# Performance work log

Hardware: AMD Instinct MI355X
Metric: run time of the kernel (lower is better)

## Reference

```python
import jax, jax.numpy as jnp
from jax import lax

D_MODEL = 1024
BATCH = 4
SEQ = 8192
DEPTH = 2

PLE_DIM = 256
NSA_HEADS = 8
NSA_HEAD_DIM = 64
NSA_GROUPS = 2
NSA_Q_PER_GROUP = NSA_HEADS // NSA_GROUPS
CMP_BLOCK = 32
CMP_STRIDE = 16
CMP_HIDDEN = 4 * NSA_HEAD_DIM
SLC_BLOCK = 64
N_SELECT = 16
WINDOW = 512
Q_BLOCK = 128
RET_HEADS = 4
RET_HEAD_DIM = 128
RET_CHUNK = 128
ROPE_BASE = 10000.0
D_FF = 4 * D_MODEL
EPS = 1e-6
MASK_VALUE = -1e30
FORCE_SCORE = 1e4

NSA_Q_W = NSA_HEADS * NSA_HEAD_DIM
NSA_KV_W = NSA_GROUPS * NSA_HEAD_DIM
NSA_GATE_W = 3 * NSA_HEADS
RET_W = RET_HEADS * RET_HEAD_DIM
IN_SPLITS = (NSA_Q_W, NSA_KV_W, NSA_KV_W, NSA_KV_W, NSA_KV_W, NSA_KV_W, NSA_KV_W, NSA_GATE_W,
             RET_W, RET_W, RET_W, RET_W, D_MODEL, D_MODEL)
D_IN = sum(IN_SPLITS)


def split_cols(z, sizes):
    out = []
    off = 0
    for s in sizes:
        out.append(z[..., off:off + s])
        off += s
    return out


def rmsnorm(x, g):
    xf = x.astype(jnp.float32)
    y = xf * lax.rsqrt(jnp.mean(xf * xf, axis=-1, keepdims=True) + EPS)
    return (y * g.astype(jnp.float32)).astype(x.dtype)


def rms_noaffine(x):
    xf = x.astype(jnp.float32)
    return xf * lax.rsqrt(jnp.mean(xf * xf, axis=-1, keepdims=True) + EPS)


def masked_softmax(s, mask):
    s = jnp.where(mask, s, MASK_VALUE)
    m = jnp.max(s, axis=-1, keepdims=True)
    e = jnp.exp(s - m) * mask
    return e / jnp.maximum(jnp.sum(e, axis=-1, keepdims=True), 1e-30)


def rope(x, pos):
    half = x.shape[-1] // 2
    inv = ROPE_BASE ** (-jnp.arange(half, dtype=jnp.float32) / half)
    ang = pos[:, None] * inv[None, :]
    cos = jnp.cos(ang)[:, None, :]
    sin = jnp.sin(ang)[:, None, :]
    x1 = x[..., :half].astype(jnp.float32)
    x2 = x[..., half:].astype(jnp.float32)
    return jnp.concatenate([x1 * cos - x2 * sin, x1 * sin + x2 * cos], axis=-1)


def nsa_mixer(q_in, kc_in, vc_in, ks_in, vs_in, kw_in, vw_in, gate_logits,
              qn_g, kn_g, pos_k, pos_v, w1_k, w2_k, w1_v, w2_v):
    B, S = q_in.shape[:2]
    G, Hg, dh = NSA_GROUPS, NSA_Q_PER_GROUP, NSA_HEAD_DIM
    dtype = q_in.dtype
    scale = dh ** -0.5
    q = rmsnorm(q_in.reshape(B, S, G, Hg, dh).transpose(0, 2, 3, 1, 4), qn_g)

    def kv_heads(z):
        return z.reshape(B, S, G, dh).transpose(0, 2, 1, 3)

    k_c, v_c = kv_heads(kc_in), kv_heads(vc_in)
    k_s, v_s = rmsnorm(kv_heads(ks_in), kn_g), kv_heads(vs_in)
    k_w, v_w = rmsnorm(kv_heads(kw_in), kn_g), kv_heads(vw_in)
    gates = jax.nn.sigmoid(gate_logits.astype(jnp.float32)).reshape(B, S, 3, G, Hg).transpose(0, 3, 4, 1, 2)

    nc = S // CMP_STRIDE
    starts = jnp.arange(nc) * CMP_STRIDE
    idx = jnp.minimum(starts[:, None] + jnp.arange(CMP_BLOCK)[None, :], S - 1)
    cmp_end = starts + CMP_BLOCK - 1

    def compress(z, pos, w1, w2):
        zb = (z[:, :, idx] + pos).reshape(B, G, nc, CMP_BLOCK * dh)
        return jax.nn.gelu(zb @ w1) @ w2

    k_cmp = rmsnorm(compress(k_c, pos_k, w1_k, w2_k), kn_g)
    v_cmp = compress(v_c, pos_v, w1_v, w2_v)

    ns = S // SLC_BLOCK
    n_sel = min(N_SELECT, ns)
    ratio = SLC_BLOCK // CMP_STRIDE
    k_blk = k_s.reshape(B, G, ns, SLC_BLOCK, dh)
    v_blk = v_s.reshape(B, G, ns, SLC_BLOCK, dh)
    b_ix = jnp.arange(B)[:, None, None, None]
    g_ix = jnp.arange(G)[None, :, None, None]

    pad = ((0, 0), (0, 0), (WINDOW, 0), (0, 0))
    k_w_pad = jnp.pad(k_w, pad)
    v_w_pad = jnp.pad(v_w, pad)

    def query_block(c):
        q0 = c * Q_BLOCK
        qc = lax.dynamic_slice_in_dim(q, q0, Q_BLOCK, axis=3)
        gc = lax.dynamic_slice_in_dim(gates, q0, Q_BLOCK, axis=3)
        t = q0 + jnp.arange(Q_BLOCK)

        s = jnp.einsum('bghqd,bgnd->bghqn', qc, k_cmp).astype(jnp.float32) * scale
        p_cmp = masked_softmax(s, cmp_end[None, :] <= t[:, None])
        o_cmp = jnp.einsum('bghqn,bgnd->bghqd', p_cmp.astype(dtype), v_cmp)

        imp = jnp.sum(p_cmp, axis=2).reshape(B, G, Q_BLOCK, ns, ratio)
        imp_blk = jnp.sum(imp, axis=-1) + jnp.pad(imp[..., :-1, -1], ((0, 0), (0, 0), (0, 0), (1, 0)))
        blk = jnp.arange(ns)[None, :]
        cur = (t // SLC_BLOCK)[:, None]
        forced = (blk == 0) | (blk == cur) | (blk == cur - 1)
        score = jnp.where(forced, FORCE_SCORE, imp_blk)
        score = jnp.where(blk > cur, MASK_VALUE, score)
        _, sel = lax.top_k(score, n_sel)
        ks = k_blk[b_ix, g_ix, sel]
        vs = v_blk[b_ix, g_ix, sel]
        kpos = sel[..., None] * SLC_BLOCK + jnp.arange(SLC_BLOCK)
        smask = (kpos <= t[:, None, None]).reshape(B, G, Q_BLOCK, n_sel * SLC_BLOCK)[:, :, None]
        s = jnp.einsum('bghqd,bgqnkd->bghqnk', qc, ks).astype(jnp.float32) * scale
        p_slc = masked_softmax(s.reshape(B, G, Hg, Q_BLOCK, n_sel * SLC_BLOCK), smask)
        o_slc = jnp.einsum('bghqnk,bgqnkd->bghqd',
                           p_slc.reshape(B, G, Hg, Q_BLOCK, n_sel, SLC_BLOCK).astype(dtype), vs)

        kw = lax.dynamic_slice_in_dim(k_w_pad, q0, Q_BLOCK + WINDOW, axis=2)
        vw = lax.dynamic_slice_in_dim(v_w_pad, q0, Q_BLOCK + WINDOW, axis=2)
        wpos = q0 - WINDOW + jnp.arange(Q_BLOCK + WINDOW)
        dist = t[:, None] - wpos[None, :]
        wmask = (dist >= 0) & (dist < WINDOW) & (wpos[None, :] >= 0)
        s = jnp.einsum('bghqd,bgkd->bghqk', qc, kw).astype(jnp.float32) * scale
        p_win = masked_softmax(s, wmask)
        o_win = jnp.einsum('bghqk,bgkd->bghqd', p_win.astype(dtype), vw)

        return gc[..., 0:1] * o_cmp + gc[..., 1:2] * o_slc + gc[..., 2:3] * o_win

    out = lax.map(query_block, jnp.arange(S // Q_BLOCK))
    return out.transpose(1, 0, 4, 2, 3, 5).reshape(B, S, NSA_Q_W).astype(dtype)


def retention(q_in, k_in, v_in, g_in):
    B, S = q_in.shape[:2]
    H, dk, C = RET_HEADS, RET_HEAD_DIM, RET_CHUNK
    dtype = q_in.dtype
    pos = jnp.arange(S, dtype=jnp.float32)
    q = rope(q_in.reshape(B, S, H, dk), pos)
    k = rope(k_in.reshape(B, S, H, dk), pos) * (dk ** -0.5)
    v = v_in.reshape(B, S, H, dk).astype(jnp.float32)
    nch = S // C

    def chunks(z):
        return z.reshape(B, nch, C, H, dk).transpose(0, 3, 1, 2, 4)

    qc, kc, vc = chunks(q), chunks(k), chunks(v)
    gamma = 1.0 - 2.0 ** (-5.0 - jnp.arange(H, dtype=jnp.float32))
    lg = jnp.log(gamma)
    n = jnp.arange(C, dtype=jnp.float32)
    diff = n[:, None] - n[None, :]
    decay = jnp.where(diff >= 0, jnp.exp(lg[:, None, None] * jnp.maximum(diff, 0.0)), 0.0)
    xi = jnp.exp(lg[:, None] * (n + 1.0))[None, :, None, :, None]
    zeta = jnp.exp(lg[:, None] * (C - 1.0 - n))[None, :, None, :, None]
    g_chunk = jnp.exp(lg * C)[None, :, None, None]

    inner = jnp.einsum('bhcnd,bhcmd->bhcnm', qc, kc) * decay[None, :, None]
    inner = jnp.einsum('bhcnm,bhcme->bhcne', inner, vc)
    kv = jnp.einsum('bhcmd,bhcme->cbhde', kc * zeta, vc)

    def step(R, kv_c):
        return g_chunk * R + kv_c, R

    _, R_prev = lax.scan(step, jnp.zeros((B, H, dk, dk), jnp.float32), kv)
    cross = jnp.einsum('bhcnd,cbhde->bhcne', qc * xi, R_prev)
    y = rms_noaffine(inner + cross)
    y = y.transpose(0, 2, 3, 1, 4).reshape(B, S, RET_W)
    return (jax.nn.silu(g_in.astype(jnp.float32)) * y).astype(dtype)


def setup_inputs(seed: int = 0) -> dict:
    key = jax.random.key(seed)
    ks = jax.random.split(key, 21)
    f32 = jnp.float32

    def nrm(k, shape, scale):
        return jax.random.normal(k, shape, f32) * scale

    def gain(k, shape):
        return 1.0 + 0.1 * jax.random.normal(k, shape, f32)

    dh = NSA_HEAD_DIM
    return {
        "x": nrm(ks[0], (BATCH, SEQ, D_MODEL), 1.0),
        "p": nrm(ks[1], (DEPTH, BATCH, SEQ, PLE_DIM), 1.0),
        "norm_mix": gain(ks[2], (DEPTH, D_MODEL)),
        "w_in": nrm(ks[3], (DEPTH, D_MODEL, D_IN), D_MODEL ** -0.5),
        "nsa_q_norm": gain(ks[4], (DEPTH, dh)),
        "nsa_k_norm": gain(ks[5], (DEPTH, dh)),
        "cmp_pos_k": nrm(ks[6], (DEPTH, CMP_BLOCK, dh), 0.1),
        "cmp_pos_v": nrm(ks[7], (DEPTH, CMP_BLOCK, dh), 0.1),
        "cmp_w1_k": nrm(ks[8], (DEPTH, CMP_BLOCK * dh, CMP_HIDDEN), (CMP_BLOCK * dh) ** -0.5),
        "cmp_w2_k": nrm(ks[9], (DEPTH, CMP_HIDDEN, dh), CMP_HIDDEN ** -0.5),
        "cmp_w1_v": nrm(ks[10], (DEPTH, CMP_BLOCK * dh, CMP_HIDDEN), (CMP_BLOCK * dh) ** -0.5),
        "cmp_w2_v": nrm(ks[11], (DEPTH, CMP_HIDDEN, dh), CMP_HIDDEN ** -0.5),
        "w_up_nsa": nrm(ks[12], (DEPTH, NSA_Q_W, D_MODEL), NSA_Q_W ** -0.5),
        "w_up_ret": nrm(ks[13], (DEPTH, RET_W, D_MODEL), RET_W ** -0.5),
        "w_out": nrm(ks[14], (DEPTH, D_MODEL, D_MODEL), D_MODEL ** -0.5),
        "norm_mlp": gain(ks[15], (DEPTH, D_MODEL)),
        "w_ff1": nrm(ks[16], (DEPTH, D_MODEL, D_FF), D_MODEL ** -0.5),
        "w_ff2": nrm(ks[17], (DEPTH, D_FF, D_MODEL), D_FF ** -0.5),
        "norm_ple": gain(ks[18], (DEPTH, D_MODEL)),
        "w_ple": nrm(ks[19], (DEPTH, PLE_DIM, D_MODEL), PLE_DIM ** -0.5),
        "w_ple_gate": nrm(ks[20], (DEPTH, D_MODEL, D_MODEL), D_MODEL ** -0.5),
    }


def reference(x, p, norm_mix, w_in, nsa_q_norm, nsa_k_norm, cmp_pos_k, cmp_pos_v,
              cmp_w1_k, cmp_w2_k, cmp_w1_v, cmp_w2_v, w_up_nsa, w_up_ret, w_out,
              norm_mlp, w_ff1, w_ff2, norm_ple, w_ple, w_ple_gate):
    for i in range(DEPTH):
        h = rmsnorm(x, norm_mix[i])
        z = h @ w_in[i]
        (q_a, kc, vc, ks_, vs_, kw, vw, g_nsa, rq, rk, rv, rg, merge_a, merge_b) = split_cols(z, IN_SPLITS)
        y_a = nsa_mixer(q_a, kc, vc, ks_, vs_, kw, vw, g_nsa, nsa_q_norm[i], nsa_k_norm[i],
                        cmp_pos_k[i], cmp_pos_v[i], cmp_w1_k[i], cmp_w2_k[i], cmp_w1_v[i], cmp_w2_v[i]) @ w_up_nsa[i]
        y_b = retention(rq, rk, rv, rg) @ w_up_ret[i]
        mix = jax.nn.sigmoid(merge_a) * y_a + jax.nn.sigmoid(merge_b) * y_b
        x = x + mix @ w_out[i]
        h = rmsnorm(x, norm_mlp[i])
        x = x + jnp.square(jax.nn.relu(h @ w_ff1[i])) @ w_ff2[i]
        gate = jax.nn.sigmoid(rmsnorm(x, norm_ple[i]) @ w_ple_gate[i])
        x = x + gate * (p[i] @ w_ple[i])
    return x
```

## Files before the change

### kernel.hip

```cpp
#include <hip/hip_runtime.h>
#include <hip/hip_cooperative_groups.h>
#include <cstdio>
#include <cstdint>
namespace cg = cooperative_groups;

typedef __attribute__((ext_vector_type(8))) short bf16x8;
typedef __attribute__((ext_vector_type(4))) float f32x4;
typedef unsigned short bf16_t;
typedef __attribute__((ext_vector_type(4))) unsigned u32x4;
#define DI __device__ __forceinline__

#define T_TOK 32768
#define SEQ 8192
#define DM 1024
#define ZS 5400
#define C_Q 0
#define C_KC 512
#define C_VC 640
#define C_KS 768
#define C_VS 896
#define C_KW 1024
#define C_VW 1152
#define C_GT 1280
#define C_RQ 1304
// ... 22 lines not shown
#define O_BIAS 41156608ull
#define O_HID 41160704ull
#define O_KCMP 45355008ull
#define O_VCMPT 45879296ull
#define O_VST 46403584ull
#define O_VWT 54857728ull
#define O_RVT 63311872ull
#define O_KZT 97128448ull
#define O_Z 130945024ull
#define O_ONSA 484839424ull
#define O_BAR 518393856ull
#define BAR_BYTES 13824
#define O_KVD 518407680ull
#define O_RP 535184896ull
#define WS_NEED 536233472ull

struct Params {
  const float* x; const float* p; const float* norm_mix; const float* w_in;
  const float* nsa_q_norm; const float* nsa_k_norm; const float* cmp_pos_k; const float* cmp_pos_v;
  const float* cmp_w1_k; const float* cmp_w2_k; const float* cmp_w1_v; const float* cmp_w2_v;
  const float* w_up_nsa; const float* w_up_ret; const float* w_out; const float* norm_mlp;
  const float* w_ff1; const float* w_ff2; const float* norm_ple; const float* w_ple; const float* w_ple_gate;
  float* out; char* ws;
};

DI unsigned pack2(float a, float b) {
  typedef __attribute__((ext_vector_type(2))) __bf16 bf2;
  typedef __attribute__((ext_vector_type(2))) float f2;
  f2 v = {a, b};
  bf2 r = __builtin_convertvector(v, bf2);
// ... 5 lines not shown
DI float bfhi(unsigned u) { return __uint_as_float(u & 0xffff0000u); }
DI float shx(float v, int mask, int lane) {
  return __int_as_float(__builtin_amdgcn_ds_bpermute((lane ^ mask) << 2, __float_as_int(v)));
}
DI uint32_t shxu(uint32_t v, int mask, int lane) {
  return (uint32_t)__builtin_amdgcn_ds_bpermute((lane ^ mask) << 2, (int)v);
}
DI float shfrom(float v, int srclane) {
  return __int_as_float(__builtin_amdgcn_ds_bpermute(srclane << 2, __float_as_int(v)));
}
DI float wave_sum(float v, int lane) {
#pragma unroll
  for (int o = 32; o > 0; o >>= 1) v += shx(v, o, lane);
  return v;
}
DI int TID() { int t = threadIdx.x; asm volatile("" : "+v"(t)); return t; }
DI float sigmoidf(float x) { return 1.f / (1.f + __expf(-x)); }
DI f32x4 mfma16(bf16x8 a, bf16x8 b, f32x4 c) { return __builtin_amdgcn_mfma_f32_16x16x32_bf16(a, b, c, 0, 0, 0); }
DI bf16x8 mk8(unsigned a, unsigned b, unsigned c, unsigned d) {
  uint4 u = make_uint4(a, b, c, d);
  return __builtin_bit_cast(bf16x8, u);
}

template <class AP, class BP>
DI void g_load(u32x4 (&ra)[4], u32x4 (&rb)[4], const AP& ap, const BP& bp, int kb, int lrow, int lch) {
#pragma unroll
  for (int i = 0; i < 4; ++i) {
    ra[i] = *(const u32x4*)(ap(lrow + 32 * i, kb) + lch * 8);
    rb[i] = *(const u32x4*)(bp(lrow + 32 * i, kb) + lch * 8);
  }
}
// ... 163 lines not shown
    if (n < N) {
      const float* s = W + (size_t)(k8 * 8) * N + n;
      float v0 = s[0], v1 = s[(size_t)N], v2 = s[(size_t)2 * N], v3 = s[(size_t)3 * N];
      float v4 = s[(size_t)4 * N], v5 = s[(size_t)5 * N], v6 = s[(size_t)6 * N], v7 = s[(size_t)7 * N];
      if (gk) {
        const float* gp = gk + k8 * 8;
        v0 *= gp[0]; v1 *= gp[1]; v2 *= gp[2]; v3 *= gp[3]; v4 *= gp[4]; v5 *= gp[5]; v6 *= gp[6]; v7 *= gp[7];
      }
      o = make_uint4(pack2(v0, v1), pack2(v2, v3), pack2(v4, v5), pack2(v6, v7));
    }
    *(uint4*)(Wt + (size_t)n * K + k8 * 8) = o;
  }
}

DI void phase0(const Params& p, const int L) {
  const int gtid = blockIdx.x * 256 + TID();
  const int gthreads = gridDim.x * 256;
  bf16_t* wl = (bf16_t*)(p.ws + O_WT);
  convert_wt(p.w_in + (size_t)L * 1024 * 5400, wl + W_IN, 1024, 5400, NPAD_IN, gtid, gthreads);
  convert_wt(p.cmp_w1_k + (size_t)L * 2048 * 256, wl + W_C1K, 2048, 256, 256, gtid, gthreads);
  convert_wt(p.cmp_w1_v + (size_t)L * 2048 * 256, wl + W_C1V, 2048, 256, 256, gtid, gthreads);
  convert_wt(p.w_up_nsa + (size_t)L * 512 * 1024, wl + W_UPA, 512, 1024, 1024, gtid, gthreads);
  convert_wt(p.w_up_ret + (size_t)L * 512 * 1024, wl + W_UPR, 512, 1024, 1024, gtid, gthreads);
  convert_wt(p.w_out + (size_t)L * 1024 * 1024, wl + W_OUT, 1024, 1024, 1024, gtid, gthreads);
  convert_wt(p.w_ff1 + (size_t)L * 1024 * 4096, wl + W_FF1, 1024, 4096, 4096, gtid, gthreads, p.norm_mlp + L * DM);
  convert_wt(p.w_ff2 + (size_t)L * 4096 * 1024, wl + W_FF2, 4096, 1024, 1024, gtid, gthreads);
  convert_wt(p.w_ple + (size_t)L * 256 * 1024, wl + W_PLE, 256, 1024, 1024, gtid, gthreads);
  convert_wt(p.w_ple_gate + (size_t)L * 1024 * 1024, wl + W_PG, 1024, 1024, 1024, gtid, gthreads, p.norm_ple + L * DM);
  if (L == 0) {
    float2* rope = (float2*)(p.ws + O_ROPE);
    for (int idx = gtid; idx < SEQ * 64; idx += gthreads) {
      int pos = idx >> 6, j = idx & 63;
      float inv = exp2f(-(float)j * (13.287712379549449f / 64.f));
      float ang = (float)pos * inv;
      double rev = (double)ang * 0.15915494309189535;
      rev -= rint(rev);
      float fr = (float)rev;
      rope[idx] = make_float2(__builtin_amdgcn_cosf(fr), __builtin_amdgcn_sinf(fr));
    }
  }
  float* part = (float*)(p.ws + O_HID);
  {
    const int n = gtid & 255;
    for (int item = (int)blockIdx.x; item < 128; item += (int)gridDim.x) {
      const int kv = item >> 6, kc = item & 63;
      const float* pos = (kv ? p.cmp_pos_v : p.cmp_pos_k) + L * 2048 + kc * 32;
      const float* w1 = (kv ? p.cmp_w1_v : p.cmp_w1_k) + (size_t)L * 2048 * 256 + (size_t)kc * 32 * 256;
      float a = 0.f;
#pragma unroll 8
      for (int k = 0; k < 32; ++k) a += pos[k] * w1[(size_t)k * 256 + n];
      part[item * 256 + n] = a;
    }
  }
}

DI void norm_phase(const float* xin, const float* g, bf16_t* h) {
  const int tid_ = TID();
  const int lane = tid_ & 63;
  const int gw = (blockIdx.x * 256 + tid_) >> 6;
  const int nw = gridDim.x * 4;
  float4 gv[4];
#pragma unroll
  for (int i = 0; i < 4; ++i) gv[i] = ((const float4*)g)[i * 64 + lane];
  for (int row = gw; row < T_TOK; row += nw) {
    const float4* xr = (const float4*)(xin + (size_t)row * DM);
    float4 v[4];
    float ss = 0.f;
#pragma unroll
    for (int i = 0; i < 4; ++i) {
      v[i] = xr[i * 64 + lane];
      ss += v[i].x * v[i].x + v[i].y * v[i].y + v[i].z * v[i].z + v[i].w * v[i].w;
    }
    ss = wave_sum(ss, lane);
    float rs = rsqrtf(ss * (1.f / 1024.f) + 1e-6f);
    uint2* hr = (uint2*)(h + (size_t)row * DM);
#pragma unroll
    for (int i = 0; i < 4; ++i) {
      uint2 o;
      o.x = pack2(v[i].x * rs * gv[i].x, v[i].y * rs * gv[i].y);
      o.y = pack2(v[i].z * rs * gv[i].z, v[i].w * rs * gv[i].w);
      hr[i * 64 + lane] = o;
    }
  }
}

DI void post_z(const Params& p, int layer) {
  const int tid_ = TID();
  const int lane = tid_ & 63;
  const int gw = (blockIdx.x * 256 + tid_) >> 6;
  const int nw = gridDim.x * 4;
  bf16_t* z = (bf16_t*)(p.ws + O_Z);
  bf16_t* vsT = (bf16_t*)(p.ws + O_VST);
  bf16_t* vwT = (bf16_t*)(p.ws + O_VWT);
  bf16_t* rvT = (bf16_t*)(p.ws + O_RVT);
  bf16_t* kzT = (bf16_t*)(p.ws + O_KZT);
  const float2* rope = (const float2*)(p.ws + O_ROPE);
  const float* qn = p.nsa_q_norm + layer * 64;
  const float* kn = p.nsa_k_norm + layer * 64;
  {
    const float* part = (const float*)(p.ws + O_HID);
    float* bias = (float*)(p.ws + O_BIAS);
    const int idx = blockIdx.x * 256 + tid_;
    if (idx < 512) {
      const int kv = idx >> 8, n = idx & 255;
      float a = 0.f;
      for (int kc = 0; kc < 64; ++kc) a += part[(kv * 64 + kc) * 256 + n];
      bias[idx] = a;
    }
  }
  for (int item = gw; item < 1024 * 36; item += nw) {
    const int tc = item / 36, slab = item - tc * 36;
    const int tok0 = tc * 32;
    const int b = tok0 >> 13, spos = tok0 & 8191;
    bf16_t* zr = z + (size_t)tok0 * ZS;
    if (slab >= 32) {
      const int s4 = slab - 32, kv = s4 >> 1, gi = s4 & 1;
      const int colbase = (kv ? C_VC : C_KC) + gi * 64;
// ... 82 lines not shown
      bf16_t* d1 = kzT + ((size_t)((b * 4 + h) * 128 + lane)) * TS + spos;
#pragma unroll
      for (int q4 = 0; q4 < 4; ++q4) {
        *(uint4*)(d1 + q4 * 8) = make_uint4(u1[q4 * 8 + 0] | (u1[q4 * 8 + 1] << 16), u1[q4 * 8 + 2] | (u1[q4 * 8 + 3] << 16),
                                            u1[q4 * 8 + 4] | (u1[q4 * 8 + 5] << 16), u1[q4 * 8 + 6] | (u1[q4 * 8 + 7] << 16));
        *(uint4*)(d1 + (size_t)64 * TS + q4 * 8) = make_uint4(u2[q4 * 8 + 0] | (u2[q4 * 8 + 1] << 16), u2[q4 * 8 + 2] | (u2[q4 * 8 + 3] << 16),
                                                              u2[q4 * 8 + 4] | (u2[q4 * 8 + 5] << 16), u2[q4 * 8 + 6] | (u2[q4 * 8 + 7] << 16));
      }
    }
  }
}

DI void phase4b(const Params& p, int layer) {
  const int tid_ = TID();
  const int lane = tid_ & 63;
  const int gw = (blockIdx.x * 256 + tid_) >> 6;
  const int nw = gridDim.x * 4;
  bf16_t* z = (bf16_t*)(p.ws + O_Z);
  const bf16_t* hid = (const bf16_t*)(p.ws + O_HID);
  bf16_t* kcmp = (bf16_t*)(p.ws + O_KCMP);
  bf16_t* vcmpT = (bf16_t*)(p.ws + O_VCMPT);
  const float* kn = p.nsa_k_norm + layer * 64;
  for (int item = gw; item < 8192; item += nw) {
    const int kv = item >> 12, row = item & 4095;
    const bf16_t* hrow = hid + ((size_t)kv * 4096 + row) * 256;
    const float* w2 = (kv ? p.cmp_w2_v : p.cmp_w2_k) + (size_t)layer * 256 * 64;
    float acc = 0.f;
    for (int k8 = 0; k8 < 32; ++k8) {
      uint4 hv = *(const uint4*)(hrow + k8 * 8);
      const float* wr = w2 + (size_t)(k8 * 8) * 64 + lane;
      acc += bflo(hv.x) * wr[0];
      acc += bfhi(hv.x) * wr[64];
// ... 1 lines not shown
      acc += bfhi(hv.y) * wr[192];
      acc += bflo(hv.z) * wr[256];
      acc += bfhi(hv.z) * wr[320];
      acc += bflo(hv.w) * wr[384];
      acc += bfhi(hv.w) * wr[448];
    }
    if (kv == 0) {
      float ss = wave_sum(acc * acc, lane);
      float rs = rsqrtf(ss * (1.f / 64.f) + 1e-6f);
      kcmp[(size_t)row * 64 + lane] = f2bf(acc * rs * kn[lane]);
    } else {
      const int bg = row >> 9, c = row & 511;
      vcmpT[((size_t)(bg * 64 + lane)) * 512 + c] = f2bf(acc);
    }
  }
  const int gtid = blockIdx.x * 256 + tid_;
  const int gthreads = gridDim.x * 256;
  for (int idx = gtid; idx < 65536; idx += gthreads) {
    const int d4 = idx & 31, e = (idx >> 5) & 127, h = (idx >> 12) & 3, b = idx >> 14;
    const float lg2 = log2f(1.f - exp2f(-5.f - (float)h));
    const float gch = exp2f(lg2 * 128.f);
    float r0 = 0.f, r1 = 0.f, r2 = 0.f, r3 = 0.f;
    bf16_t* ptr = z + ((size_t)(b * SEQ + e)) * ZS + C_RV + h * 128 + d4 * 4;
    for (int c0 = 0; c0 < 64; c0 += 16) {
      typedef __attribute__((ext_vector_type(2))) unsigned u32x2;
      u32x2 v[16];
#pragma unroll
      for (int i = 0; i < 16; ++i) v[i] = *(const u32x2*)(ptr + (size_t)(c0 + i) * 128 * ZS);
#pragma unroll
      for (int i = 0; i < 16; ++i) {
        u32x2 o;
        o.x = pack2(r0, r1);
// ... 558 lines not shown
    bf16_t* zr = zc + (size_t)n * ZS;
#pragma unroll
    for (int et = 0; et < 8; ++et) {
      const int e0 = et * 16 + quad * 4;
      uint2 gv = *(const uint2*)(zr + C_RG + h * 128 + e0);
      float g0 = bflo(gv.x), g1 = bfhi(gv.x), g2 = bflo(gv.y), g3 = bfhi(gv.y);
      uint2 o;
      o.x = pack2(acc[et][nt][0] * rs * g0 * sigmoidf(g0), acc[et][nt][1] * rs * g1 * sigmoidf(g1));
      o.y = pack2(acc[et][nt][2] * rs * g2 * sigmoidf(g2), acc[et][nt][3] * rs * g3 * sigmoidf(g3));
      *(uint2*)(zr + C_RQ + h * 128 + e0) = o;
    }
  }
}

#define GEMM_TILE_LOOP(NT)                                                             \
  for (int q_ = (int)(blockIdx.x >> 3), per_ = (int)(gridDim.x >> 3), xcd_ = (int)(blockIdx.x & 7), mt = 0, ntile = 0; \
       q_ < 32 * (NT) && ((mt = (((xcd_ + 8 * (q_ / (8 * (NT)))) << 3) + ((q_ % (8 * (NT))) & 7)), ntile = ((q_ % (8 * (NT))) >> 3)), true); \
       q_ += per_)

#define XB_TMO      128
#define XB_XCNT(j)  (256  + 64 * (j))
#define XB_XSUB(j)  (1280 + 64 * (j))
#define XB_XGEN(j)  (2304 + 64 * (j))
#define XB_TOP      3328
#define XB_TOPGEN   3392
#define XB_SPIN_CAP (1u << 20)
DI unsigned xb_ld(unsigned* p) { return __hip_atomic_load(p, __ATOMIC_RELAXED, __HIP_MEMORY_SCOPE_AGENT); }
DI unsigned xb_add(unsigned* p, unsigned v) { return __hip_atomic_fetch_add(p, v, __ATOMIC_RELAXED, __HIP_MEMORY_SCOPE_AGENT); }
DI unsigned xb_xcc_id() { return (unsigned)__builtin_amdgcn_s_getreg((3 << 11) | 20) & 0xFu; }
#define XB_SPIN(cond, bar) do { unsigned _sp = 0; while (cond) { __builtin_amdgcn_s_sleep(1); \
    if ((++_sp & 255u) == 0u) { if (xb_ld(&(bar)[XB_TMO])) break; if (_sp > XB_SPIN_CAP) { atomicAdd(&(bar)[XB_TMO], 1u); break; } } } } while (0)

DI void xcd_barrier(unsigned* bar, const unsigned x, const unsigned nloc, const unsigned nx) {
  asm volatile("s_waitcnt vmcnt(0)" ::: "memory");
  __syncthreads();
  if (TID() == 0) {
    __builtin_amdgcn_s_waitcnt(0);
    const unsigned old = xb_add(&bar[XB_XSUB(x)], 1u);
    const unsigned gen = old / nloc;
    if (old + 1u == (gen + 1u) * nloc) {
      __builtin_amdgcn_fence(__ATOMIC_RELEASE, "agent");
      asm volatile("s_waitcnt vmcnt(0)" ::: "memory");
      const unsigned og = xb_add(&bar[XB_TOP], 1u);
      const unsigned tg = og / nx;
      if (og + 1u == (tg + 1u) * nx) xb_add(&bar[XB_TOPGEN], 1u);
      else XB_SPIN(xb_ld(&bar[XB_TOPGEN]) == tg, bar);
      __builtin_amdgcn_fence(__ATOMIC_ACQUIRE, "agent");
      xb_add(&bar[XB_XGEN(x)], 1u);
      asm volatile("s_waitcnt vmcnt(0)" ::: "memory");
    } else {
      XB_SPIN(xb_ld(&bar[XB_XGEN(x)]) == gen, bar);
      __builtin_amdgcn_fence(__ATOMIC_ACQUIRE, "agent");
      asm volatile("s_waitcnt vmcnt(0)" ::: "memory");
    }
  }
  __syncthreads();
}

__global__ void __launch_bounds__(256, 2) mega(Params p) {
  __shared__ __attribute__((aligned(16))) bf16_t lds[32768];
  cg::grid_group grid = cg::this_grid();
  const int nb = gridDim.x;
  bf16_t* wt = (bf16_t*)(p.ws + O_WT);
  bf16_t* z = (bf16_t*)(p.ws + O_Z);
  bf16_t* hbuf = (bf16_t*)(p.ws + O_VST);
  bf16_t* ubuf = z;
  bf16_t* p16 = (bf16_t*)(p.ws + O_KVD);
  float* rowpart = (float*)(p.ws + O_RP);
  bf16_t* hid = (bf16_t*)(p.ws + O_HID);
  const float* bias = (const float*)(p.ws + O_BIAS);

  unsigned* bar = (unsigned*)(p.ws + O_BAR);
  const unsigned xb_x = xb_xcc_id();
  if (TID() == 0) (void)xb_add(&bar[XB_XCNT(xb_x)], 1u);
  unsigned xb_nloc = 1u, xb_nx = 1u;

  for (int layer = 0; layer < 2; ++layer) {
    const bf16_t* wl = wt;
    const float* xin = (layer == 0) ? p.x : p.out;

    phase0(p, layer);
    norm_phase(xin, p.norm_mix + layer * DM, hbuf);
    if (layer == 0) {
      grid.sync();
      unsigned mine = 0u, cnt = 0u;
#pragma unroll
      for (unsigned j = 0; j < 16; ++j) {
        const unsigned c = xb_ld(&bar[XB_XCNT(j)]);
        cnt += (c > 0u) ? 1u : 0u;
        mine = (j == xb_x) ? c : mine;
      }
      xb_nloc = __builtin_amdgcn_readfirstlane(mine > 0u ? mine : 1u);
      xb_nx = __builtin_amdgcn_readfirstlane(cnt > 0u ? cnt : 1u);
    } else {
      xcd_barrier(bar, xb_x, xb_nloc, xb_nx);
    }

    GEMM_TILE_LOOP(43) {
      const int m0 = mt * 128, n0 = ntile * 128;
      f32x4 acc[4][4];
      zero_acc(acc);
      gemm_accum(acc, RowPtr{hbuf + (size_t)m0 * DM, DM}, RowPtr{wl + W_IN + (size_t)n0 * 1024, 1024}, 16, lds);
      gemm_epi_staged(acc, m0, n0, lds, [&](int, int, f32x4&) {}, z, ZS, ZS);
    }
    xcd_barrier(bar, xb_x, xb_nloc, xb_nx);

    post_z(p, layer);
    xcd_barrier(bar, xb_x, xb_nloc, xb_nx);

    for (int t = (blockIdx.x < 128) ? (int)blockIdx.x : (int)blockIdx.x; t < 128 + 1024; t += (t < 128) ? 2048 : (nb - 128)) {
      f32x4 acc[4][4];
      zero_acc(acc);
      if (t < 128) {
        const int kv = t >> 6, mt = (t >> 1) & 31, ntile = t & 1;
        const int m0 = mt * 128, n0 = ntile * 128;
        const bf16_t* kvd = (const bf16_t*)(p.ws + O_KVD) + (size_t)kv * 8 * SEQ * 64;
        auto ap = [&](int r, int kb) -> const bf16_t* {
          int row = m0 + r;
          int bg = row >> 9, c = row & 511;
          int tk = 16 * c + kb;
          tk = tk > (SEQ - 1) ? (SEQ - 1) : tk;
          return kvd + ((size_t)(bg * SEQ + tk)) * 64;
        };
        gemm_accum(acc, ap, RowPtr{wl + (kv ? W_C1V : W_C1K) + (size_t)n0 * 2048, 2048}, 32, lds);
        const float* bs = bias + kv * 256;
// ... 15 lines not shown
      } else {
        const int idx = t - 128;
        const int c = idx & 63, bh = idx >> 6;
        const bf16_t* rvT = (const bf16_t*)(p.ws + O_RVT) + ((size_t)bh * 128) * TS + c * 128;
        const bf16_t* kzT = (const bf16_t*)(p.ws + O_KZT) + ((size_t)bh * 128) * TS + c * 128;
        gemm_accum(acc, RowPtr{rvT, TS}, RowPtr{kzT, TS}, 2, lds);
        bf16_t* dst = z + ((size_t)((bh >> 2) * SEQ + c * 128)) * ZS + C_RV + (bh & 3) * 128;
        gemm_epi_staged(acc, 0, 0, lds, [&](int, int, f32x4&) {}, dst, ZS, 128);
      }
    }
    xcd_barrier(bar, xb_x, xb_nloc, xb_nx);

    phase4b(p, layer);
    {
      const float* pl = p.p + (size_t)layer * T_TOK * 256;
      const int gtid = blockIdx.x * 256 + TID();
      const int gthreads = nb * 256;
      for (int i = gtid; i < T_TOK * 32; i += gthreads) {
        float4 a = ((const float4*)pl)[2 * i], b2 = ((const float4*)pl)[2 * i + 1];
        ((uint4*)p16)[i] = make_uint4(pack2(a.x, a.y), pack2(a.z, a.w), pack2(b2.x, b2.y), pack2(b2.z, b2.w));
      }
    }
    xcd_barrier(bar, xb_x, xb_nloc, xb_nx);

    float nsa_c;
    {
      const int ln = TID() & 63;
      float gq = fabsf(p.nsa_q_norm[layer * 64 + ln]), gk = fabsf(p.nsa_k_norm[layer * 64 + ln]);
#pragma unroll
      for (int o = 32; o > 0; o >>= 1) {
        gq = fmaxf(gq, shx(gq, o, ln));
        gk = fmaxf(gk, shx(gk, o, ln));
      }
      nsa_c = 8.f * gq * gk;
    }
    const bool nsa_fx = nsa_c < 30.f;
    const float nsa_cl = nsa_c * 1.4426950408889634f;
    for (int t = blockIdx.x; t < 2048; t += nb) {
      if (t < 1024) {
        const int tile = (t < 512) ? 127 - (t >> 3) : ((t - 512) >> 3), bg = t & 7;
        if (nsa_fx) nsa_tile<true>(p, bg >> 1, bg & 1, tile, lds, nsa_cl);
        else nsa_tile<false>(p, bg >> 1, bg & 1, tile, lds, 0.f);
      } else {
        const int idx = t - 1024;
        ret_tile(p, idx >> 8, (idx >> 6) & 3, idx & 63, lds);
      }
    }
    xcd_barrier(bar, xb_x, xb_nloc, xb_nx);

    GEMM_TILE_LOOP(8) {
      const int m0 = mt * 128, n0 = ntile * 128;
      f32x4 acc[4][4];
      zero_acc(acc);
// ... 3 lines not shown
        uint2 ub = *(const uint2*)(z + (size_t)m * ZS + C_MB + n);
        a[0] *= sigmoidf(bflo(ua.x)) / sigmoidf(bflo(ub.x));
        a[1] *= sigmoidf(bfhi(ua.x)) / sigmoidf(bfhi(ub.x));
        a[2] *= sigmoidf(bflo(ua.y)) / sigmoidf(bflo(ub.y));
        a[3] *= sigmoidf(bfhi(ua.y)) / sigmoidf(bfhi(ub.y));
      });
      gemm_accum(acc, RowPtr{z + (size_t)m0 * ZS + C_RQ, ZS}, RowPtr{wl + W_UPR + (size_t)n0 * 512, 512}, 8, lds);
      gemm_epi_staged(acc, m0, n0, lds, [&](int m, int n, f32x4& a) {
        uint2 ub = *(const uint2*)(z + (size_t)m * ZS + C_MB + n);
        a[0] *= sigmoidf(bflo(ub.x)); a[1] *= sigmoidf(bfhi(ub.x));
        a[2] *= sigmoidf(bflo(ub.y)); a[3] *= sigmoidf(bfhi(ub.y));
      }, z + C_RK, ZS, 1024);
    }
    xcd_barrier(bar, xb_x, xb_nloc, xb_nx);

    GEMM_TILE_LOOP(8) {
      const int m0 = mt * 128, n0 = ntile * 128;
      f32x4 acc[4][4];
      zero_acc(acc);
      gemm_accum(acc, RowPtr{z + (size_t)m0 * ZS + C_RK, ZS}, RowPtr{wl + W_OUT + (size_t)n0 * 1024, 1024}, 16, lds);
      gemm_epi_resid(acc, m0, n0, ntile, lds, xin, p.out, hbuf, rowpart);
    }
    xcd_barrier(bar, xb_x, xb_nloc, xb_nx);

    GEMM_TILE_LOOP(32) {
      const int m0 = mt * 128, n0 = ntile * 128;
      f32x4 acc[4][4];
      zero_acc(acc);
      float rsv[4];
      row_rs(rsv, rowpart, m0);
      gemm_accum(acc, RowPtr{hbuf + (size_t)m0 * DM, DM}, RowPtr{wl + W_FF1 + (size_t)n0 * 1024, 1024}, 16, lds);
      scale_rows(acc, rsv);
      gemm_epi_staged(acc, m0, n0, lds, [&](int, int, f32x4& a) {
        float r0 = fmaxf(a[0], 0.f), r1 = fmaxf(a[1], 0.f), r2 = fmaxf(a[2], 0.f), r3 = fmaxf(a[3], 0.f);
        a[0] = r0 * r0; a[1] = r1 * r1; a[2] = r2 * r2; a[3] = r3 * r3;
      }, ubuf, 4096, 4096);
    }
    xcd_barrier(bar, xb_x, xb_nloc, xb_nx);

    GEMM_TILE_LOOP(8) {
      const int m0 = mt * 128, n0 = ntile * 128;
      f32x4 acc[4][4];
      zero_acc(acc);
      gemm_accum(acc, RowPtr{ubuf + (size_t)m0 * 4096, 4096}, RowPtr{wl + W_FF2 + (size_t)n0 * 4096, 4096}, 64, lds);
      gemm_epi_resid(acc, m0, n0, ntile, lds, p.out, p.out, hbuf, rowpart);
    }
    xcd_barrier(bar, xb_x, xb_nloc, xb_nx);

    GEMM_TILE_LOOP(8) {
      const int m0 = mt * 128, n0 = ntile * 128;
      f32x4 acc[4][4];
      zero_acc(acc);
      gemm_accum(acc, RowPtr{p16 + (size_t)m0 * 256, 256}, RowPtr{wl + W_PLE + (size_t)n0 * 256, 256}, 4, lds);
      bf16_t* ppb = z + (size_t)T_TOK * 256;
      gemm_epi_staged(acc, m0, n0, lds, [&](int, int, f32x4&) {}, ppb, DM, 1024);
      zero_acc(acc);
      float rsv[4];
      row_rs(rsv, rowpart, m0);
      gemm_accum(acc, RowPtr{hbuf + (size_t)m0 * DM, DM}, RowPtr{wl + W_PG + (size_t)n0 * 1024, 1024}, 16, lds);
      scale_rows(acc, rsv);
// ... 5 lines not shown
                         xv.z + sigmoidf(a[2]) * bflo(pv.y), xv.w + sigmoidf(a[3]) * bfhi(pv.y));
      });
    }
    xcd_barrier(bar, xb_x, xb_nloc, xb_nx);
  }
}

extern "C" void kernel_launch(void* const* d_in, const int* in_sizes, int n_in,
                              void* d_out, int out_size, void* d_ws, size_t ws_size,
                              hipStream_t stream) {
  static int grid_blocks = 0;
  if (!grid_blocks) {
    int dev = 0, cus = 0, per_cu = 0;
    hipGetDevice(&dev);
    hipDeviceGetAttribute(&cus, hipDeviceAttributeMultiprocessorCount, dev);
    hipOccupancyMaxActiveBlocksPerMultiprocessor(&per_cu, mega, 256, 0);
    if (per_cu > 2) per_cu = 2;
    if (per_cu < 1) per_cu = 1;
    grid_blocks = cus * per_cu;
  }
  if (ws_size < WS_NEED) {
    fprintf(stderr, "workspace too small: %zu < %llu\n", ws_size, (unsigned long long)WS_NEED);
    return;
  }
  Params p{};
  p.x = (const float*)d_in[0]; p.p = (const float*)d_in[1]; p.norm_mix = (const float*)d_in[2]; p.w_in = (const float*)d_in[3];
  p.nsa_q_norm = (const float*)d_in[4]; p.nsa_k_norm = (const float*)d_in[5]; p.cmp_pos_k = (const float*)d_in[6];
  p.cmp_pos_v = (const float*)d_in[7]; p.cmp_w1_k = (const float*)d_in[8]; p.cmp_w2_k = (const float*)d_in[9];
  p.cmp_w1_v = (const float*)d_in[10]; p.cmp_w2_v = (const float*)d_in[11]; p.w_up_nsa = (const float*)d_in[12];
  p.w_up_ret = (const float*)d_in[13]; p.w_out = (const float*)d_in[14]; p.norm_mlp = (const float*)d_in[15];
  p.w_ff1 = (const float*)d_in[16]; p.w_ff2 = (const float*)d_in[17]; p.norm_ple = (const float*)d_in[18];
  p.w_ple = (const float*)d_in[19]; p.w_ple_gate = (const float*)d_in[20];
  p.out = (float*)d_out; p.ws = (char*)d_ws;
  hipMemsetAsync((char*)d_ws + O_BAR, 0, BAR_BYTES, stream);
  void* args[] = {&p};
  hipError_t e = hipLaunchCooperativeKernel((void*)mega, dim3(grid_blocks), dim3(256), args, 0, stream);
  if (e != hipSuccess) fprintf(stderr, "cooperative launch failed: %s (grid %d)\n", hipGetErrorString(e), grid_blocks);
}
```

Before: 6.067 ms.

## Merge block pairs into 512-thread blocks with 256x256 GEMM tiles

Each persistent block now has 512 threads, one per CU, and runs as two virtual 256-thread halves for the non-GEMM phases. Most projection GEMMs (w_in, w_out, ff1, ff2) move to 256x256 tiles that share 128 KB of dynamic LDS across all 8 waves, with swizzled double-buffered K-slices. The aim is more operand reuse per tile and less global/L2 traffic on these matmuls. The trade-off is one block per CU and more accumulator registers per wave, and tile counts no longer divide evenly (w_in uses 22 N-tiles of 256 over 5400 columns).

```diff
diff --git a/kernel.hip b/kernel.hip
--- a/kernel.hip
+++ b/kernel.hip
@@ -60,6 +60,7 @@
 #define O_KVD 518407680ull
 #define O_RP 535184896ull
 #define WS_NEED 536233472ull
+#define DYN_LDS 131072
 
 struct Params {
   const float* x; const float* p; const float* norm_mix; const float* w_in;
@@ -95,7 +96,10 @@
   for (int o = 32; o > 0; o >>= 1) v += shx(v, o, lane);
   return v;
 }
-DI int TID() { int t = threadIdx.x; asm volatile("" : "+v"(t)); return t; }
+DI int TID() { int t = threadIdx.x & 255; asm volatile("" : "+v"(t)); return t; }
+DI int HALF() { return __builtin_amdgcn_readfirstlane((int)(threadIdx.x >> 8)); }
+#define VBID ((int)(blockIdx.x * 2) + HALF())
+#define NVB ((int)(gridDim.x * 2))
 DI float sigmoidf(float x) { return 1.f / (1.f + __expf(-x)); }
 DI f32x4 mfma16(bf16x8 a, bf16x8 b, f32x4 c) { return __builtin_amdgcn_mfma_f32_16x16x32_bf16(a, b, c, 0, 0, 0); }
 DI bf16x8 mk8(unsigned a, unsigned b, unsigned c, unsigned d) {
@@ -289,8 +293,8 @@
 }
 
 DI void phase0(const Params& p, const int L) {
-  const int gtid = blockIdx.x * 256 + TID();
-  const int gthreads = gridDim.x * 256;
+  const int gtid = VBID * 256 + TID();
+  const int gthreads = NVB * 256;
   bf16_t* wl = (bf16_t*)(p.ws + O_WT);
   convert_wt(p.w_in + (size_t)L * 1024 * 5400, wl + W_IN, 1024, 5400, NPAD_IN, gtid, gthreads);
   convert_wt(p.cmp_w1_k + (size_t)L * 2048 * 256, wl + W_C1K, 2048, 256, 256, gtid, gthreads);
@@ -317,7 +321,7 @@
   float* part = (float*)(p.ws + O_HID);
   {
     const int n = gtid & 255;
-    for (int item = (int)blockIdx.x; item < 128; item += (int)gridDim.x) {
+    for (int item = VBID; item < 128; item += NVB) {
       const int kv = item >> 6, kc = item & 63;
       const float* pos = (kv ? p.cmp_pos_v : p.cmp_pos_k) + L * 2048 + kc * 32;
       const float* w1 = (kv ? p.cmp_w1_v : p.cmp_w1_k) + (size_t)L * 2048 * 256 + (size_t)kc * 32 * 256;
@@ -332,8 +336,8 @@
 DI void norm_phase(const float* xin, const float* g, bf16_t* h) {
   const int tid_ = TID();
   const int lane = tid_ & 63;
-  const int gw = (blockIdx.x * 256 + tid_) >> 6;
-  const int nw = gridDim.x * 4;
+  const int gw = (VBID * 256 + tid_) >> 6;
+  const int nw = NVB * 4;
   float4 gv[4];
 #pragma unroll
   for (int i = 0; i < 4; ++i) gv[i] = ((const float4*)g)[i * 64 + lane];
@@ -362,8 +366,8 @@
 DI void post_z(const Params& p, int layer) {
   const int tid_ = TID();
   const int lane = tid_ & 63;
-  const int gw = (blockIdx.x * 256 + tid_) >> 6;
-  const int nw = gridDim.x * 4;
+  const int gw = (VBID * 256 + tid_) >> 6;
+  const int nw = NVB * 4;
   bf16_t* z = (bf16_t*)(p.ws + O_Z);
   bf16_t* vsT = (bf16_t*)(p.ws + O_VST);
   bf16_t* vwT = (bf16_t*)(p.ws + O_VWT);
@@ -375,7 +379,7 @@
   {
     const float* part = (const float*)(p.ws + O_HID);
     float* bias = (float*)(p.ws + O_BIAS);
-    const int idx = blockIdx.x * 256 + tid_;
+    const int idx = VBID * 256 + tid_;
     if (idx < 512) {
       const int kv = idx >> 8, n = idx & 255;
       float a = 0.f;
@@ -488,8 +492,8 @@
 DI void phase4b(const Params& p, int layer) {
   const int tid_ = TID();
   const int lane = tid_ & 63;
-  const int gw = (blockIdx.x * 256 + tid_) >> 6;
-  const int nw = gridDim.x * 4;
+  const int gw = (VBID * 256 + tid_) >> 6;
+  const int nw = NVB * 4;
   bf16_t* z = (bf16_t*)(p.ws + O_Z);
   const bf16_t* hid = (const bf16_t*)(p.ws + O_HID);
   bf16_t* kcmp = (bf16_t*)(p.ws + O_KCMP);
@@ -521,8 +525,8 @@
       vcmpT[((size_t)(bg * 64 + lane)) * 512 + c] = f2bf(acc);
     }
   }
-  const int gtid = blockIdx.x * 256 + tid_;
-  const int gthreads = gridDim.x * 256;
+  const int gtid = VBID * 256 + tid_;
+  const int gthreads = NVB * 256;
   for (int idx = gtid; idx < 65536; idx += gthreads) {
     const int d4 = idx & 31, e = (idx >> 5) & 127, h = (idx >> 12) & 3, b = idx >> 14;
     const float lg2 = log2f(1.f - exp2f(-5.f - (float)h));
@@ -1111,8 +1115,159 @@
 }
 
 #define GEMM_TILE_LOOP(NT)                                                             \
+  for (int qp_ = (int)(blockIdx.x >> 3), per_ = (int)(gridDim.x >> 3), xcd_ = (int)(blockIdx.x & 7), q_ = 0, mt = 0, ntile = 0; \
+       2 * qp_ < 32 * (NT) && ((q_ = 2 * qp_ + HALF()), (mt = (((xcd_ + 8 * (q_ / (8 * (NT)))) << 3) + ((q_ % (8 * (NT))) & 7)), ntile = ((q_ % (8 * (NT))) >> 3)), true); \
+       qp_ += per_)
+
+
+DI int TID8() { int t = threadIdx.x; asm volatile("" : "+v"(t)); return t; }
+DI void g8_load(u32x4 (&ra)[4], u32x4 (&rb)[4], const bf16_t* a, size_t lda, const bf16_t* b, size_t ldb, int kb, int lrow, int lch) {
+#pragma unroll
+  for (int i = 0; i < 4; ++i) {
+    ra[i] = *(const u32x4*)(a + (size_t)(lrow + 64 * i) * lda + kb * 64 + lch * 8);
+    rb[i] = *(const u32x4*)(b + (size_t)(lrow + 64 * i) * ldb + kb * 64 + lch * 8);
+  }
+}
+DI void g8_store(bf16_t* S, const u32x4 (&ra)[4], const u32x4 (&rb)[4], int lrow, int lch) {
+#pragma unroll
+  for (int i = 0; i < 4; ++i) {
+    const int r = lrow + 64 * i;
+    const int off = r * 64 + ((lch ^ ((r >> 1) & 7)) << 3);
+    *(u32x4*)(S + off) = ra[i];
+    *(u32x4*)(S + 16384 + off) = rb[i];
+  }
+}
+DI void g8_compute(f32x4 (&acc)[8][4], const bf16_t* S, int wm, int wn, int lane) {
+#pragma unroll
+  for (int ks = 0; ks < 2; ++ks) {
+    bf16x8 af[8], bfr[4];
+#pragma unroll
+    for (int i = 0; i < 8; ++i) {
+      const int r = wm * 128 + i * 16 + (lane & 15);
+      af[i] = *(const bf16x8*)(S + r * 64 + (((ks * 4 + (lane >> 4)) ^ ((r >> 1) & 7)) << 3));
+    }
+#pragma unroll
+    for (int j = 0; j < 4; ++j) {
+      const int r = wn * 64 + j * 16 + (lane & 15);
+      bfr[j] = *(const bf16x8*)(S + 16384 + r * 64 + (((ks * 4 + (lane >> 4)) ^ ((r >> 1) & 7)) << 3));
+    }
+    __builtin_amdgcn_s_setprio(1);
+#pragma unroll
+    for (int i = 0; i < 8; ++i)
+#pragma unroll
+      for (int j = 0; j < 4; ++j) acc[i][j] = mfma16(bfr[j], af[i], acc[i][j]);
+    __builtin_amdgcn_s_setprio(0);
+  }
+}
+DI void gemm8_accum(f32x4 (&acc)[8][4], const bf16_t* a, size_t lda, const bf16_t* b, size_t ldb, int nkb, bf16_t* L) {
+  const int tid = TID8(), lane = tid & 63, w = tid >> 6;
+  const int wm = w >> 2, wn = w & 3;
+  const int lrow = tid >> 3, lch = tid & 7;
+  u32x4 ra[4], rb[4];
+  __syncthreads();
+  g8_load(ra, rb, a, lda, b, ldb, 0, lrow, lch);
+  g8_store(L, ra, rb, lrow, lch);
+  __syncthreads();
+  for (int kb = 0; kb < nkb; ++kb) {
+    const int s = kb & 1;
+    const int k1 = (kb + 1 < nkb) ? kb + 1 : kb;
+    g8_load(ra, rb, a, lda, b, ldb, k1, lrow, lch);
+    __builtin_amdgcn_sched_barrier(0);
+    g8_compute(acc, L + s * 32768, wm, wn, lane);
+    g8_store(L + (s ^ 1) * 32768, ra, rb, lrow, lch);
+    __syncthreads();
+  }
+}
+DI void zero_acc8(f32x4 (&acc)[8][4]) {
+#pragma unroll
+  for (int i = 0; i < 8; ++i)
+#pragma unroll
+    for (int j = 0; j < 4; ++j) acc[i][j] = f32x4{0.f, 0.f, 0.f, 0.f};
+}
+template <class F>
+DI void gemm8_epi_staged(f32x4 (&acc)[8][4], int m0, int n0, bf16_t* L, F f, bf16_t* dst, size_t ld, int nmax) {
+  const int tid = TID8(), lane = tid & 63, w = tid >> 6;
+  const int wm = w >> 2, wn = w & 3;
+#pragma unroll
+  for (int half = 0; half < 2; ++half) {
+    if (wm == half) {
+#pragma unroll
+      for (int i = 0; i < 8; ++i)
+#pragma unroll
+        for (int j = 0; j < 4; ++j) {
+          const int ml = i * 16 + (lane & 15);
+          const int nl = wn * 64 + j * 16 + (lane >> 4) * 4;
+          f32x4 a = acc[i][j];
+          f(m0 + half * 128 + ml, n0 + nl, a);
+          uint2 u;
+          u.x = pack2(a[0], a[1]);
+          u.y = pack2(a[2], a[3]);
+          *(uint2*)(L + ml * 264 + nl) = u;
+        }
+    }
+    __syncthreads();
+#pragma unroll
+    for (int it = 0; it < 8; ++it) {
+      const int idx = tid + 512 * it;
+      const int row = idx >> 5, ch = idx & 31;
+      const u32x4 v = *(const u32x4*)(L + row * 264 + ch * 8);
+      const int n = n0 + ch * 8;
+      if (n < nmax) *(u32x4*)(dst + (size_t)(m0 + half * 128 + row) * ld + n) = v;
+    }
+    __syncthreads();
+  }
+}
+DI void gemm8_epi_resid(f32x4 (&acc)[8][4], int m0, int n0, int ntile8, bf16_t* L, const float* xin, float* out, bf16_t* xb, float* rowpart) {
+  const int tid = TID8(), lane = tid & 63, w = tid >> 6;
+  const int wm = w >> 2, wn = w & 3;
+  float* red = (float*)L;
+#pragma unroll
+  for (int i = 0; i < 8; ++i) {
+    const int ml = wm * 128 + i * 16 + (lane & 15);
+    const size_t rowoff = (size_t)(m0 + ml) * DM;
+    float ss = 0.f;
+#pragma unroll
+    for (int j = 0; j < 4; ++j) {
+      const int n = n0 + wn * 64 + j * 16 + (lane >> 4) * 4;
+      const float4 xv = *(const float4*)(xin + rowoff + n);
+      const float o0 = xv.x + acc[i][j][0], o1 = xv.y + acc[i][j][1], o2 = xv.z + acc[i][j][2], o3 = xv.w + acc[i][j][3];
+      *(float4*)(out + rowoff + n) = make_float4(o0, o1, o2, o3);
+      ss += o0 * o0 + o1 * o1 + o2 * o2 + o3 * o3;
+      uint2 u;
+      u.x = pack2(o0, o1);
+      u.y = pack2(o2, o3);
+      *(uint2*)(xb + rowoff + n) = u;
+    }
+    ss += shx(ss, 16, lane);
+    ss += shx(ss, 32, lane);
+    if ((lane >> 4) == 0) red[wn * 256 + ml] = ss;
+  }
+  __syncthreads();
+  {
+    const int row = tid & 255, h = tid >> 8;
+    rowpart[(size_t)(ntile8 * 2 + h) * T_TOK + m0 + row] = red[(2 * h) * 256 + row] + red[(2 * h + 1) * 256 + row];
+  }
+}
+DI void row_rs8(float (&rsv)[8], const float* rowpart, int m0) {
+  const int tid = TID8(), lane = tid & 63, wm = tid >> 8;
+#pragma unroll
+  for (int i = 0; i < 8; ++i) {
+    const int m = m0 + wm * 128 + i * 16 + (lane & 15);
+    float s = 0.f;
+#pragma unroll
+    for (int t = 0; t < 8; ++t) s += rowpart[(size_t)t * T_TOK + m];
+    rsv[i] = rsqrtf(s * (1.f / 1024.f) + 1e-6f);
+  }
+}
+DI void scale_rows8(f32x4 (&acc)[8][4], const float (&rsv)[8]) {
+#pragma unroll
+  for (int i = 0; i < 8; ++i)
+#pragma unroll
+    for (int j = 0; j < 4; ++j) acc[i][j] *= rsv[i];
+}
+#define GEMM8_TILE_LOOP(NT8)                                                            \
   for (int q_ = (int)(blockIdx.x >> 3), per_ = (int)(gridDim.x >> 3), xcd_ = (int)(blockIdx.x & 7), mt = 0, ntile = 0; \
-       q_ < 32 * (NT) && ((mt = (((xcd_ + 8 * (q_ / (8 * (NT)))) << 3) + ((q_ % (8 * (NT))) & 7)), ntile = ((q_ % (8 * (NT))) >> 3)), true); \
+       q_ < 16 * (NT8) && ((mt = (((xcd_ + 8 * (q_ / (4 * (NT8)))) << 2) + ((q_ % (4 * (NT8))) & 3)), ntile = ((q_ % (4 * (NT8))) >> 2)), true); \
        q_ += per_)
 
 #define XB_TMO      128
@@ -1131,7 +1286,7 @@
 DI void xcd_barrier(unsigned* bar, const unsigned x, const unsigned nloc, const unsigned nx) {
   asm volatile("s_waitcnt vmcnt(0)" ::: "memory");
   __syncthreads();
-  if (TID() == 0) {
+  if (threadIdx.x == 0) {
     __builtin_amdgcn_s_waitcnt(0);
     const unsigned old = xb_add(&bar[XB_XSUB(x)], 1u);
     const unsigned gen = old / nloc;
@@ -1154,10 +1309,11 @@
   __syncthreads();
 }
 
-__global__ void __launch_bounds__(256, 2) mega(Params p) {
-  __shared__ __attribute__((aligned(16))) bf16_t lds[32768];
+__global__ void __launch_bounds__(512, 2) mega(Params p) {
+  extern __shared__ __attribute__((aligned(16))) bf16_t lds_all[];
+  bf16_t* lds = lds_all + HALF() * 32768;
   cg::grid_group grid = cg::this_grid();
-  const int nb = gridDim.x;
+  const int nb = NVB;
   bf16_t* wt = (bf16_t*)(p.ws + O_WT);
   bf16_t* z = (bf16_t*)(p.ws + O_Z);
   bf16_t* hbuf = (bf16_t*)(p.ws + O_VST);
@@ -1169,7 +1325,7 @@
 
   unsigned* bar = (unsigned*)(p.ws + O_BAR);
   const unsigned xb_x = xb_xcc_id();
-  if (TID() == 0) (void)xb_add(&bar[XB_XCNT(xb_x)], 1u);
+  if (threadIdx.x == 0) (void)xb_add(&bar[XB_XCNT(xb_x)], 1u);
   unsigned xb_nloc = 1u, xb_nx = 1u;
 
   for (int layer = 0; layer < 2; ++layer) {
@@ -1193,19 +1349,19 @@
       xcd_barrier(bar, xb_x, xb_nloc, xb_nx);
     }
 
-    GEMM_TILE_LOOP(43) {
-      const int m0 = mt * 128, n0 = ntile * 128;
-      f32x4 acc[4][4];
-      zero_acc(acc);
-      gemm_accum(acc, RowPtr{hbuf + (size_t)m0 * DM, DM}, RowPtr{wl + W_IN + (size_t)n0 * 1024, 1024}, 16, lds);
-      gemm_epi_staged(acc, m0, n0, lds, [&](int, int, f32x4&) {}, z, ZS, ZS);
+    GEMM8_TILE_LOOP(22) {
+      const int m0 = mt * 256, n0 = ntile * 256;
+      f32x4 acc8[8][4];
+      zero_acc8(acc8);
+      gemm8_accum(acc8, hbuf + (size_t)m0 * DM, DM, wl + W_IN + (size_t)n0 * 1024, 1024, 16, lds_all);
+      gemm8_epi_staged(acc8, m0, n0, lds_all, [&](int, int, f32x4&) {}, z, ZS, ZS);
     }
     xcd_barrier(bar, xb_x, xb_nloc, xb_nx);
 
     post_z(p, layer);
     xcd_barrier(bar, xb_x, xb_nloc, xb_nx);
 
-    for (int t = (blockIdx.x < 128) ? (int)blockIdx.x : (int)blockIdx.x; t < 128 + 1024; t += (t < 128) ? 2048 : (nb - 128)) {
+    for (int u_ = (int)blockIdx.x, t = 0; (u_ < 64 || u_ - 64 < 512) && ((t = (u_ < 64) ? 2 * u_ + HALF() : 128 + 2 * (u_ - 64) + HALF()), true); u_ = (u_ < 64) ? 1 << 20 : u_ + (int)gridDim.x - 64) {
       f32x4 acc[4][4];
       zero_acc(acc);
       if (t < 128) {
@@ -1251,7 +1407,7 @@
     phase4b(p, layer);
     {
       const float* pl = p.p + (size_t)layer * T_TOK * 256;
-      const int gtid = blockIdx.x * 256 + TID();
+      const int gtid = VBID * 256 + TID();
       const int gthreads = nb * 256;
       for (int i = gtid; i < T_TOK * 32; i += gthreads) {
         float4 a = ((const float4*)pl)[2 * i], b2 = ((const float4*)pl)[2 * i + 1];
@@ -1273,7 +1429,7 @@
     }
     const bool nsa_fx = nsa_c < 30.f;
     const float nsa_cl = nsa_c * 1.4426950408889634f;
-    for (int t = blockIdx.x; t < 2048; t += nb) {
+    for (int t = VBID; t < 2048; t += nb) {
       if (t < 1024) {
         const int tile = (t < 512) ? 127 - (t >> 3) : ((t - 512) >> 3), bg = t & 7;
         if (nsa_fx) nsa_tile<true>(p, bg >> 1, bg & 1, tile, lds, nsa_cl);
@@ -1307,36 +1463,36 @@
     }
     xcd_barrier(bar, xb_x, xb_nloc, xb_nx);
 
-    GEMM_TILE_LOOP(8) {
-      const int m0 = mt * 128, n0 = ntile * 128;
-      f32x4 acc[4][4];
-      zero_acc(acc);
-      gemm_accum(acc, RowPtr{z + (size_t)m0 * ZS + C_RK, ZS}, RowPtr{wl + W_OUT + (size_t)n0 * 1024, 1024}, 16, lds);
-      gemm_epi_resid(acc, m0, n0, ntile, lds, xin, p.out, hbuf, rowpart);
+    GEMM8_TILE_LOOP(4) {
+      const int m0 = mt * 256, n0 = ntile * 256;
+      f32x4 acc8[8][4];
+      zero_acc8(acc8);
+      gemm8_accum(acc8, z + (size_t)m0 * ZS + C_RK, ZS, wl + W_OUT + (size_t)n0 * 1024, 1024, 16, lds_all);
+      gemm8_epi_resid(acc8, m0, n0, ntile, lds_all, xin, p.out, hbuf, rowpart);
     }
     xcd_barrier(bar, xb_x, xb_nloc, xb_nx);
 
-    GEMM_TILE_LOOP(32) {
-      const int m0 = mt * 128, n0 = ntile * 128;
-      f32x4 acc[4][4];
-      zero_acc(acc);
-      float rsv[4];
-      row_rs(rsv, rowpart, m0);
-      gemm_accum(acc, RowPtr{hbuf + (size_t)m0 * DM, DM}, RowPtr{wl + W_FF1 + (size_t)n0 * 1024, 1024}, 16, lds);
-      scale_rows(acc, rsv);
-      gemm_epi_staged(acc, m0, n0, lds, [&](int, int, f32x4& a) {
+    GEMM8_TILE_LOOP(16) {
+      const int m0 = mt * 256, n0 = ntile * 256;
+      f32x4 acc8[8][4];
+      zero_acc8(acc8);
+      float rsv[8];
+      row_rs8(rsv, rowpart, m0);
+      gemm8_accum(acc8, hbuf + (size_t)m0 * DM, DM, wl + W_FF1 + (size_t)n0 * 1024, 1024, 16, lds_all);
+      scale_rows8(acc8, rsv);
+      gemm8_epi_staged(acc8, m0, n0, lds_all, [&](int, int, f32x4& a) {
         float r0 = fmaxf(a[0], 0.f), r1 = fmaxf(a[1], 0.f), r2 = fmaxf(a[2], 0.f), r3 = fmaxf(a[3], 0.f);
         a[0] = r0 * r0; a[1] = r1 * r1; a[2] = r2 * r2; a[3] = r3 * r3;
       }, ubuf, 4096, 4096);
     }
     xcd_barrier(bar, xb_x, xb_nloc, xb_nx);
 
-    GEMM_TILE_LOOP(8) {
-      const int m0 = mt * 128, n0 = ntile * 128;
-      f32x4 acc[4][4];
-      zero_acc(acc);
-      gemm_accum(acc, RowPtr{ubuf + (size_t)m0 * 4096, 4096}, RowPtr{wl + W_FF2 + (size_t)n0 * 4096, 4096}, 64, lds);
-      gemm_epi_resid(acc, m0, n0, ntile, lds, p.out, p.out, hbuf, rowpart);
+    GEMM8_TILE_LOOP(4) {
+      const int m0 = mt * 256, n0 = ntile * 256;
+      f32x4 acc8[8][4];
+      zero_acc8(acc8);
+      gemm8_accum(acc8, ubuf + (size_t)m0 * 4096, 4096, wl + W_FF2 + (size_t)n0 * 4096, 4096, 64, lds_all);
+      gemm8_epi_resid(acc8, m0, n0, ntile, lds_all, p.out, p.out, hbuf, rowpart);
     }
     xcd_barrier(bar, xb_x, xb_nloc, xb_nx);
 
@@ -1372,8 +1528,9 @@
     int dev = 0, cus = 0, per_cu = 0;
     hipGetDevice(&dev);
     hipDeviceGetAttribute(&cus, hipDeviceAttributeMultiprocessorCount, dev);
-    hipOccupancyMaxActiveBlocksPerMultiprocessor(&per_cu, mega, 256, 0);
-    if (per_cu > 2) per_cu = 2;
+    hipFuncSetAttribute((const void*)mega, hipFuncAttributeMaxDynamicSharedMemorySize, DYN_LDS);
+    hipOccupancyMaxActiveBlocksPerMultiprocessor(&per_cu, mega, 512, DYN_LDS);
+    if (per_cu > 1) per_cu = 1;
     if (per_cu < 1) per_cu = 1;
     grid_blocks = cus * per_cu;
   }
@@ -1392,6 +1549,6 @@
   p.out = (float*)d_out; p.ws = (char*)d_ws;
   hipMemsetAsync((char*)d_ws + O_BAR, 0, BAR_BYTES, stream);
   void* args[] = {&p};
-  hipError_t e = hipLaunchCooperativeKernel((void*)mega, dim3(grid_blocks), dim3(256), args, 0, stream);
+  hipError_t e = hipLaunchCooperativeKernel((void*)mega, dim3(grid_blocks), dim3(512), args, DYN_LDS, stream);
   if (e != hipSuccess) fprintf(stderr, "cooperative launch failed: %s (grid %d)\n", hipGetErrorString(e), grid_blocks);
 }
```

Result: faster. 5.633 ms (-7.2%).
